# Optimization experiments

Measured on AMD Instinct MI355X. Metric: run time of the kernel, lower is better.

The kernel has to match this reference:

```python
"""Hybrid bidirectional encoder block (Hymba-style parallel head groups).

One trunk layer = RMSNorm -> single combined input projection whose columns are
partitioned between (A) a bidirectional S5 diagonal state-space group and (B) a
multi-head latent attention group (DeepSeek-V3 style, low-rank compressed q and kv,
decoupled rotary key), each group RMS-normalised, concatenated, single output
projection, residual add; then RMSNorm -> squared-ReLU MLP -> residual add.
A final RMSNorm follows the stack.

Inputs:  x_prompt (BATCH, SEQ, D_MODEL), x_sample (DEC_BATCH, DEC_SEQ, D_MODEL)
Outputs: (y_prompt (BATCH, SEQ, D_MODEL), y_sample (DEC_BATCH, DEC_SEQ, D_MODEL))
"""
import math
import jax, jax.numpy as jnp
from jax import lax

D_MODEL = 1024
BATCH = 8
SEQ = 4096
DEPTH = 1
DEC_BATCH = 1
DEC_SEQ = 16384

N_HEADS = 8
QK_NOPE = 64
QK_ROPE = 32
V_DIM = 64
Q_RANK = 256
KV_RANK = 128
ATTN_W = N_HEADS * V_DIM
Q_BLOCK = 128
ROPE_THETA = 10000.0
SSM_W = D_MODEL // 2
SSM_GROUP = 16
SSM_GROUPS = SSM_W // SSM_GROUP
SSM_STATE = 64
N_DIR = 2
DT_MIN = 1e-3
DT_MAX = 1e-1
IN_W = Q_RANK + KV_RANK + QK_ROPE + SSM_W
MIX_W = ATTN_W + SSM_W
D_FF = 4 * D_MODEL
EPS = 1e-6


def rms_norm(x, g):
    xf = x.astype(jnp.float32)
    y = xf * lax.rsqrt(jnp.mean(xf * xf, axis=-1, keepdims=True) + EPS)
    return (y * g.astype(jnp.float32)).astype(x.dtype)


def rope_tables(length):
    pos = jnp.arange(length, dtype=jnp.float32)
    inv = ROPE_THETA ** (-jnp.arange(0, QK_ROPE, 2, dtype=jnp.float32) / QK_ROPE)
    ang = pos[:, None] * inv[None, :]
    return jnp.cos(ang), jnp.sin(ang)


def apply_rope(x, cos, sin):
    half = QK_ROPE // 2
    xf = x.astype(jnp.float32)
    x1, x2 = xf[..., :half], xf[..., half:]
    return jnp.concatenate([x1 * cos - x2 * sin, x2 * cos + x1 * sin], axis=-1).astype(x.dtype)


def mla_attention(c_q, c_kv, k_rope_raw, q_norm_g, w_uq, kv_norm_g, w_ukv):
    b, l, _ = c_q.shape
    q = (rms_norm(c_q, q_norm_g) @ w_uq).reshape(b, l, N_HEADS, QK_NOPE + QK_ROPE)
    kv = (rms_norm(c_kv, kv_norm_g) @ w_ukv).reshape(b, l, N_HEADS, QK_NOPE + V_DIM)
    k_nope, v = kv[..., :QK_NOPE], kv[..., QK_NOPE:]
    cos, sin = rope_tables(l)
    q_rope = apply_rope(q[..., QK_NOPE:], cos[:, None, :], sin[:, None, :])
    k_rope = apply_rope(k_rope_raw, cos, sin)
    q = jnp.concatenate([q[..., :QK_NOPE], q_rope], axis=-1)
    k = jnp.concatenate(
        [k_nope, jnp.broadcast_to(k_rope[:, :, None, :], (b, l, N_HEADS, QK_ROPE))], axis=-1)
    scale = 1.0 / math.sqrt(QK_NOPE + QK_ROPE)
    nb = l // Q_BLOCK
    q_blocks = q.reshape(b, nb, Q_BLOCK, N_HEADS, QK_NOPE + QK_ROPE).transpose(1, 0, 2, 3, 4)

    def attend(qb):
        s = jnp.einsum('bqhd,bkhd->bhqk', qb, k).astype(jnp.float32) * scale
        p = jax.nn.softmax(s, axis=-1).astype(v.dtype)
        return jnp.einsum('bhqk,bkhd->bqhd', p, v)

    o = lax.map(attend, q_blocks)
    return o.transpose(1, 0, 2, 3, 4).reshape(b, l, ATTN_W)


def _ssm_combine(left, right):
    a1, b1 = left
    a2, b2 = right
    return a1 * a2, a2 * b1 + b2


def s5_bidirectional_glu(u, lam_re, lam_im, log_dt, b_re, b_im, c_re, c_im, d_skip, w_glu, b_glu):
    bsz, l, _ = u.shape
    ug = u.astype(jnp.float32).reshape(bsz, l, SSM_GROUPS, SSM_GROUP)
    uc = ug.astype(jnp.complex64)
    y = jnp.zeros_like(ug)
    for d in range(N_DIR):
        lam = lax.complex(lam_re[d].astype(jnp.float32), lam_im[d].astype(jnp.float32))
        dt = jnp.exp(log_dt[d].astype(jnp.float32))[:, None]
        a_bar = jnp.exp(lam * dt)
        b_mat = lax.complex(b_re[d].astype(jnp.float32), b_im[d].astype(jnp.float32))
        c_mat = lax.complex(c_re[d].astype(jnp.float32), c_im[d].astype(jnp.float32))
        b_bar = ((a_bar - 1.0) / lam)[..., None] * b_mat
        bu = jnp.einsum('blgh,gnh->blgn', uc, b_bar)
        a_seq = jnp.broadcast_to(a_bar, bu.shape)
        _, states = lax.associative_scan(_ssm_combine, (a_seq, bu), axis=1, reverse=(d == 1))
        y = y + jnp.real(jnp.einsum('blgn,ghn->blgh', states, c_mat))
    y = y + d_skip.astype(jnp.float32).reshape(SSM_GROUPS, SSM_GROUP) * ug
    y = y.reshape(bsz, l, SSM_W).astype(u.dtype)
    g = jax.nn.gelu(y)
    return g * jax.nn.sigmoid(g @ w_glu + b_glu)


def encoder_layer(x, norm1_g, w_in, q_norm_g, w_uq, kv_norm_g, w_ukv,
                  lam_re, lam_im, log_dt, b_re, b_im, c_re, c_im, d_skip, w_glu, b_glu,
                  attn_out_g, ssm_out_g, w_out, norm2_g, w_mlp1, w_mlp2):
    h = rms_norm(x, norm1_g)
    proj = h @ w_in
    c_q, c_kv, k_rope, u = jnp.split(
        proj, [Q_RANK, Q_RANK + KV_RANK, Q_RANK + KV_RANK + QK_ROPE], axis=-1)
    a = mla_attention(c_q, c_kv, k_rope, q_norm_g, w_uq, kv_norm_g, w_ukv)
    s = s5_bidirectional_glu(u, lam_re, lam_im, log_dt, b_re, b_im, c_re, c_im,
                             d_skip, w_glu, b_glu)
    mixed = jnp.concatenate([rms_norm(a, attn_out_g), rms_norm(s, ssm_out_g)], axis=-1)
    x = x + mixed @ w_out
    h = rms_norm(x, norm2_g)
    x = x + jnp.square(jax.nn.relu(h @ w_mlp1)) @ w_mlp2
    return x


def trunk(x, norm1_g, w_in, q_norm_g, w_uq, kv_norm_g, w_ukv,
          lam_re, lam_im, log_dt, b_re, b_im, c_re, c_im, d_skip, w_glu, b_glu,
          attn_out_g, ssm_out_g, w_out, norm2_g, w_mlp1, w_mlp2, final_g):
    for i in range(DEPTH):
        x = encoder_layer(x, norm1_g[i], w_in[i], q_norm_g[i], w_uq[i], kv_norm_g[i], w_ukv[i],
                          lam_re[i], lam_im[i], log_dt[i], b_re[i], b_im[i], c_re[i], c_im[i],
                          d_skip[i], w_glu[i], b_glu[i], attn_out_g[i], ssm_out_g[i], w_out[i],
                          norm2_g[i], w_mlp1[i], w_mlp2[i])
    return rms_norm(x, final_g)


def setup_inputs(seed: int = 0) -> dict:
    key = jax.random.key(seed)
    ks = jax.random.split(key, 32)
    f32 = jnp.float32

    def nrm(k, shape, scale):
        return jax.random.normal(k, shape, f32) * scale

    def gain(k, shape):
        return 1.0 + 0.02 * jax.random.normal(k, shape, f32)

    G, N, H = SSM_GROUPS, SSM_STATE, SSM_GROUP
    lam_re = -0.5 + 0.01 * jax.random.normal(ks[8], (DEPTH, N_DIR, G, N), f32)
    lam_im = math.pi * jnp.arange(N, dtype=f32) + 0.01 * jax.random.normal(ks[9], (DEPTH, N_DIR, G, N), f32)
    log_dt = jax.random.uniform(ks[10], (DEPTH, N_DIR, G), f32,
                                minval=math.log(DT_MIN), maxval=math.log(DT_MAX))
    return {
        "x_prompt": jax.random.normal(ks[0], (BATCH, SEQ, D_MODEL), f32),
        "x_sample": jax.random.normal(ks[1], (DEC_BATCH, DEC_SEQ, D_MODEL), f32),
        "norm1_g": gain(ks[2], (DEPTH, D_MODEL)),
        "w_in": nrm(ks[3], (DEPTH, D_MODEL, IN_W), D_MODEL ** -0.5),
        "q_norm_g": gain(ks[4], (DEPTH, Q_RANK)),
        "w_uq": nrm(ks[5], (DEPTH, Q_RANK, N_HEADS * (QK_NOPE + QK_ROPE)), Q_RANK ** -0.5),
        "kv_norm_g": gain(ks[6], (DEPTH, KV_RANK)),
        "w_ukv": nrm(ks[7], (DEPTH, KV_RANK, N_HEADS * (QK_NOPE + V_DIM)), KV_RANK ** -0.5),
        "lam_re": lam_re,
        "lam_im": lam_im,
        "log_dt": log_dt,
        "b_re": nrm(ks[11], (DEPTH, N_DIR, G, N, H), (2.0 * H) ** -0.5),
        "b_im": nrm(ks[12], (DEPTH, N_DIR, G, N, H), (2.0 * H) ** -0.5),
        "c_re": nrm(ks[13], (DEPTH, N_DIR, G, H, N), (2.0 * N) ** -0.5),
        "c_im": nrm(ks[14], (DEPTH, N_DIR, G, H, N), (2.0 * N) ** -0.5),
        "d_skip": nrm(ks[15], (DEPTH, SSM_W), 1.0),
        "w_glu": nrm(ks[16], (DEPTH, SSM_W, SSM_W), SSM_W ** -0.5),
        "b_glu": nrm(ks[17], (DEPTH, SSM_W), 0.01),
        "attn_out_g": gain(ks[18], (DEPTH, ATTN_W)),
        "ssm_out_g": gain(ks[19], (DEPTH, SSM_W)),
        "w_out": nrm(ks[20], (DEPTH, MIX_W, D_MODEL), MIX_W ** -0.5),
        "norm2_g": gain(ks[21], (DEPTH, D_MODEL)),
        "w_mlp1": nrm(ks[22], (DEPTH, D_MODEL, D_FF), D_MODEL ** -0.5),
        "w_mlp2": nrm(ks[23], (DEPTH, D_FF, D_MODEL), D_FF ** -0.5),
        "final_g": gain(ks[24], (D_MODEL,)),
    }


def reference(x_prompt, x_sample, norm1_g, w_in, q_norm_g, w_uq, kv_norm_g, w_ukv,
              lam_re, lam_im, log_dt, b_re, b_im, c_re, c_im, d_skip, w_glu, b_glu,
              attn_out_g, ssm_out_g, w_out, norm2_g, w_mlp1, w_mlp2, final_g):
    y_prompt = trunk(x_prompt, norm1_g, w_in, q_norm_g, w_uq, kv_norm_g, w_ukv,
                     lam_re, lam_im, log_dt, b_re, b_im, c_re, c_im, d_skip, w_glu, b_glu,
                     attn_out_g, ssm_out_g, w_out, norm2_g, w_mlp1, w_mlp2, final_g)
    y_sample = trunk(x_sample, norm1_g, w_in, q_norm_g, w_uq, kv_norm_g, w_ukv,
                     lam_re, lam_im, log_dt, b_re, b_im, c_re, c_im, d_skip, w_glu, b_glu,
                     attn_out_g, ssm_out_g, w_out, norm2_g, w_mlp1, w_mlp2, final_g)
    return (y_prompt, y_sample)
```

## Files before the change

### kernel.hip

```cpp
#include <hip/hip_runtime.h>
#include <cstdint>
#include <cstdio>

typedef unsigned short bf16_t;
typedef short bf16x8 __attribute__((ext_vector_type(8)));
typedef float f32x4 __attribute__((ext_vector_type(4)));
typedef float f32x2 __attribute__((ext_vector_type(2)));
typedef unsigned u32x4 __attribute__((ext_vector_type(4)));
typedef unsigned u32x2 __attribute__((ext_vector_type(2)));
#define LAS __attribute__((address_space(3)))

constexpr int DM = 1024, M_TOK = 49152, M_PROMPT = 32768, SEQ_P = 4096, SEQ_S = 16384;
constexpr int NH = 8, DQK = 96, DNOPE = 64, DROPE = 32, DV = 64, QR = 256, KVR = 128;
constexpr int SSMW = 512, NG = 32, GH = 16, NS = 64, DFF = 4096, INW = 928;
constexpr int CT = 16, NCHUNK = M_TOK / CT;
constexpr float EPS = 1e-6f;
constexpr float QSCALE = 0.10206207261596575f * 1.4426950408889634f;

constexpr size_t MiB = 1u << 20;
constexpr size_t WS_CTL = 0;
constexpr size_t WS_WIN = 1 * MiB;
constexpr size_t WS_WUQ = 3 * MiB;
constexpr size_t WS_WUKV = 3 * MiB + 384 * 1024;
constexpr size_t WS_WGLU = 4 * MiB;
constexpr size_t WS_WOUT = 5 * MiB;
constexpr size_t WS_W1 = 7 * MiB;
constexpr size_t WS_W2 = 15 * MiB;
constexpr size_t WS_MQ = 23 * MiB;
constexpr size_t WS_SP = 31 * MiB;
constexpr size_t WS_ROPE = 35 * MiB;
constexpr size_t WS_STAT = 37 * MiB;
constexpr size_t WS_AT = 39 * MiB;
constexpr size_t WS_PROJ = 40 * MiB;
constexpr size_t WS_UA = 88 * MiB;
constexpr size_t WS_XB = 184 * MiB;
constexpr size_t WS_MIX = 312 * MiB;
constexpr size_t WS_END = 408 * MiB;
enum { ST_RSTD1 = 0, ST_SSQ = 1, ST_SSKV = 2, ST_SSA = 3, ST_SSS = 4, ST_SSX1 = 5, ST_SSX2 = 6 };

struct Params {
    const float* in[25];
    float* out;
    unsigned char* ws;
    int ph_lo, ph_hi;
};

__device__ __forceinline__ unsigned f2bf(float f) { unsigned u = __builtin_bit_cast(unsigned, f); return (u + 0x7fffu + ((u >> 16) & 1u)) >> 16; }
__device__ __forceinline__ unsigned pk2(float lo, float hi) { return f2bf(lo) | (f2bf(hi) << 16); }
__device__ __forceinline__ float bf2f(unsigned short b) { return __builtin_bit_cast(float, (unsigned)b << 16); }
__device__ __forceinline__ void store8bf(bf16_t* p, f32x4 a, f32x4 b) {
    u32x4 w; w.x = pk2(a[0], a[1]); w.y = pk2(a[2], a[3]); w.z = pk2(b[0], b[1]); w.w = pk2(b[2], b[3]); *(u32x4*)p = w;
}
__device__ __forceinline__ void load8bf(const bf16_t* p, f32x4& a, f32x4& b) {
    const u32x4 w = *(const u32x4*)p;
    a[0] = __builtin_bit_cast(float, w.x << 16); a[1] = __builtin_bit_cast(float, w.x & 0xffff0000u);
// ... 91 lines not shown
};
struct EpiOut {
    const float* xp; const float* xs; const float* ssq_s; float* x1; bf16_t* x1b; float* ssq_x1;
    __device__ __forceinline__ float* ssq(int) const { return ssq_x1; }
    __device__ __forceinline__ float operator()(int row, int col, f32x4 v0, f32x4 v1) const {
        const float r = rsqrtf(ssq_s[row] * (1.f / 512) + EPS);
        const float* xr = (row < M_PROMPT ? xp + (size_t)row * DM : xs + (size_t)(row - M_PROMPT) * DM) + col;
        v0 = *(const f32x4*)xr + v0 * r; v1 = *(const f32x4*)(xr + 4) + v1 * r;
        float* o = x1 + (size_t)row * DM + col; *(f32x4*)o = v0; *(f32x4*)(o + 4) = v1;
        store8bf(x1b + (size_t)row * DM + col, v0, v1); return sumsq8(v0, v1);
    }
};
struct EpiMlp1 {
    const float* ssq_x1; bf16_t* hb; int r0, pad;
    __device__ __forceinline__ float* ssq(int) const { return nullptr; }
    __device__ __forceinline__ float operator()(int row, int col, f32x4 v0, f32x4 v1) const {
        const float r = rsqrtf(ssq_x1[r0 + row] * (1.f / DM) + EPS);
#pragma unroll
        for (int i = 0; i < 4; ++i) { float a = fmaxf(v0[i] * r, 0.f), b = fmaxf(v1[i] * r, 0.f); v0[i] = a * a; v1[i] = b * b; }
        store8bf(hb + (size_t)row * DFF + col, v0, v1); return 0.f;
    }
};
struct EpiMlp2 {
    float* x; float* ssq_x2; int r0, pad;
    __device__ __forceinline__ float* ssq(int) const { return ssq_x2; }
    __device__ __forceinline__ float operator()(int row, int col, f32x4 v0, f32x4 v1) const {
        float* o = x + (size_t)row * DM + col;
        v0 = *(const f32x4*)o + v0; v1 = *(const f32x4*)(o + 4) + v1;
        *(f32x4*)o = v0; *(f32x4*)(o + 4) = v1; return sumsq8(v0, v1);
    }
};


namespace pg8 {
constexpr int BM = 256, BK = 64, HALF = 128, HTB = HALF * BK * 2, STAGE_BYTES = 8 * HTB, NXCD = 8, WGM = 8;
__host__ __device__ __forceinline__ int lds_byte(int r, int c) { const int st = (r >> 4) * 2 + (c >> 5), rr = r & 15, cc = c & 31, ob = rr * 64 + cc * 2; return st * 1024 + (ob ^ (((ob >> 9) & 1) << 5)); }
__host__ __device__ __forceinline__ void stage_rc(int b, int& R, int& C) { const int st = b / 1024, sb = b % 1024, swz = sb ^ (((sb >> 9) & 1) << 5); R = (st >> 1) * 16 + swz / 64; C = (st & 1) * 32 + (swz % 64) / 2; }
struct Unit { int pm, pn; };
struct Gemm { const bf16_t* A; const bf16_t* Bt; int M, N, K, lda, ldb, a_pn_off, resc_t; const float* ssa; const float* sss; };
struct StaticOrder {
    int nM, nN, nwg, G, c;
    __device__ void init(int M, int N, int G_, int c_) { nM = M / BM; nN = N / BM; nwg = nM * nN; G = G_; c = c_; }
    __device__ bool next(int i, Unit& u) const {
        const long L = (long)i * G + c; if (L >= nwg) return false;
        int wgid = (int)L; { const int q = nwg / NXCD, r = nwg % NXCD, xcd = wgid % NXCD, off = wgid / NXCD; wgid = (xcd < r ? xcd * (q + 1) : r * (q + 1) + (xcd - r) * q) + off; }
        const int nig = WGM * nN, gid = wgid / nig, fm = gid * WGM, gsz = (nM - fm) < WGM ? (nM - fm) : WGM;
        u.pm = fm + ((wgid % nig) % gsz); u.pn = (wgid % nig) / gsz; return true;
    }
};
template <class E> struct EpiW {
    E e;
// ... 384 lines not shown
                MQ[((size_t)g * 256 + rr) * 512 + 256 + s] = (bf16_t)f2bf(part == 0 ? v.r : -v.i);
            }
            {
                const int j = rr >> 4, hp = rr & 15;
                const cpx a = cmul(apow(lr, li, dt, (float)(dir == 0 ? CT - 1 - j : j)), bfac(lr, li, dt));
                const size_t bi_ = ((size_t)(dir * NG + g) * NS + n) * GH + hp;
                const cpx v = cmul(a, {b_re[bi_], b_im[bi_]});
                SP[((size_t)g * 256 + s) * 256 + rr] = (bf16_t)f2bf(part == 0 ? v.r : v.i);
            }
        }
        for (int i = gw * 64 + lane; i < 2 * NG * NS; i += NGW * 64) {
            const float lr = lam_re[i], li = lam_im[i], dt = expf(log_dt[i >> 6]);
            const cpx a = apow(lr, li, dt, (float)CT); AT[2 * i] = a.r; AT[2 * i + 1] = a.i;
        }
    }
}


namespace att {
using s16x4 = __attribute__((ext_vector_type(4))) short;
using f32x16 = __attribute__((ext_vector_type(16))) float;
constexpr int QBLK = 32, KVBLK = 64;
constexpr int SHM_V = KVBLK * DV * 2, SHM_K = KVBLK * 256;
constexpr int OFF_V = 0, OFF_K = 2 * SHM_V, OFF_WS = 2 * SHM_V + 2 * SHM_K;
constexpr float THRL = 8.f;
#define KSWZ(row, colB) ((row) * 256 + ((colB) ^ (((row) & 7) << 4)))
#define SBAR() __builtin_amdgcn_sched_barrier(0)
__device__ __forceinline__ int crow(int r, int hi) { return (r & 3) + 8 * (r >> 2) + 4 * hi; }
__device__ __forceinline__ unsigned cvtpk(float lo, float hi) { unsigned r; asm volatile("v_cvt_pk_bf16_f32 %0, %1, %2" : "=v"(r) : "v"(lo), "v"(hi)); return r; }
__device__ __forceinline__ void partialSM(f32x16& p0, f32x16& p1, float& m_reg, float& alpha) {
    float pmax = p0[0];
#pragma unroll
    for (int r = 1; r < 16; ++r) pmax = fmaxf(pmax, p0[r]);
#pragma unroll
    for (int r = 0; r < 16; ++r) pmax = fmaxf(pmax, p1[r]);
    { auto rr = __builtin_amdgcn_permlane32_swap(__float_as_uint(pmax), __float_as_uint(pmax), false, false); pmax = fmaxf(__uint_as_float(rr[0]), __uint_as_float(rr[1])); }
    float mn;
    if (__builtin_expect(__all(pmax - m_reg <= THRL), 1)) { mn = m_reg; alpha = 1.f; }
    else { mn = fmaxf(m_reg, pmax); alpha = __builtin_amdgcn_exp2f(m_reg - mn); m_reg = mn; }
#pragma unroll
    for (int r = 0; r < 16; ++r) { p0[r] -= mn; p1[r] -= mn; }
#pragma unroll
    for (int r = 0; r < 16; ++r) p0[r] = __builtin_amdgcn_exp2f(p0[r]);
}
__device__ __forceinline__ void finishSM(f32x16& p0, f32x16& p1, float alpha, float& l_reg, bf16x8& pa0, bf16x8& pa1, bf16x8& pa2, bf16x8& pa3) {
#pragma unroll
    for (int r = 0; r < 16; ++r) p1[r] = __builtin_amdgcn_exp2f(p1[r]);
// ... 37 lines not shown
}
__device__ __forceinline__ void attn_unit(const bf16_t* __restrict__ Q, const bf16_t* __restrict__ K, const bf16_t* __restrict__ V, bf16_t* __restrict__ MIX, float* __restrict__ ssq_a,
                                          int row0, int h, int s0, int seq, LAS unsigned char* lds) {
    int tid = threadIdx.x; asm volatile("" : "+v"(tid));
    const int wid = tid >> 6, lane = tid & 63, r32 = lane & 31, hi = lane >> 5;
    LAS unsigned char* V_lds = lds + OFF_V; LAS unsigned char* K_lds = lds + OFF_K;
    LAS float* wsf = (LAS float*)(lds + OFF_WS) + wid * 64; LAS float* li_l = wsf; LAS float* al_l = wsf + 32;
    float m_reg = -1e30f, l_reg = 0; f32x16 o[2] = {}; bf16x8 qr[DQK / 16];
    const bf16_t* Qw = Q + (size_t)(row0 + wid * QBLK + r32) * 768 + h * DQK + hi * 8;
#pragma unroll
    for (int d0 = 0; d0 < DQK / 16; ++d0) qr[d0] = *(const bf16x8*)(Qw + d0 * 16);
    const bf16_t* Kh = K + (size_t)s0 * 768 + h * DQK; const bf16_t* Vh = V + (size_t)s0 * 512 + h * DV;
    const int kr0 = tid / 12, kc0 = tid % 12, kr1 = (512 + tid) / 12, kc1 = (512 + tid) % 12, vr = tid >> 3, vc = tid & 7;
    const bool k2 = tid < 256;
    const int kst0 = KSWZ(kr0, kc0 * 16), kst1 = KSWZ(kr1, kc1 * 16), vst = v_st(vr, vc * 8);
    const bf16_t* kg0 = Kh + (size_t)kr0 * 768 + kc0 * 8; const bf16_t* kg1 = Kh + (size_t)kr1 * 768 + kc1 * 8; const bf16_t* vg = Vh + (size_t)vr * 512 + vc * 8;
    const int vb0 = (int)(unsigned)(uintptr_t)V_lds + v_rd_base(lane);
    struct { bf16x8 k0, k1, v; } sr_[2];
#define SLOAD(i, kk0) do { sr_[i].k0 = *(const bf16x8*)(kg0 + (size_t)(kk0) * 768); if (k2) sr_[i].k1 = *(const bf16x8*)(kg1 + (size_t)(kk0) * 768); sr_[i].v = *(const bf16x8*)(vg + (size_t)(kk0) * 512); } while (0)
#define SWRITE(b, i) do { *(LAS bf16x8*)(V_lds + (b) * SHM_V + vst) = sr_[i].v; *(LAS bf16x8*)(K_lds + (b) * SHM_K + kst0) = sr_[i].k0; if (k2) *(LAS bf16x8*)(K_lds + (b) * SHM_K + kst1) = sr_[i].k1; } while (0)
#define RESC(a) do { if (__any((a) < 1.f)) { if (hi == 0) al_l[r32] = (a); asm volatile("s_waitcnt lgkmcnt(0)" ::: "memory"); \
    _Pragma("unroll") for (int d = 0; d < 2; ++d) _Pragma("unroll") for (int r = 0; r < 16; ++r) o[d][r] *= al_l[crow(r, hi)]; } } while (0)
    f32x16 pA0, pA1, pB0, pB1; float alA, alB; bf16x8 pa0, pa1, pa2, pa3; const int NT = seq / KVBLK;
    SLOAD(0, 0); SWRITE(0, 0); __syncthreads();
    qkt(pA0, pA1, K_lds, qr, r32, hi); partialSM(pA0, pA1, m_reg, alA);
    SLOAD(1, KVBLK); SLOAD(0, 2 * KVBLK);
    SWRITE(1, 1); __syncthreads();
    for (int j = 1; j + 1 < NT; j += 2) {
        SBAR(); qkt(pB0, pB1, K_lds + SHM_K, qr, r32, hi);
        finishSM(pA0, pA1, alA, l_reg, pa0, pa1, pa2, pa3); SBAR();
        SLOAD(1, (j + 2) * KVBLK); SBAR();
        pv_one<0>(o[0], vb0, pa0, pa1, pa2, pa3); pv_one<1>(o[1], vb0, pa0, pa1, pa2, pa3); partialSM(pB0, pB1, m_reg, alB);
        __syncthreads(); SWRITE(0, 0);
        RESC(alB); __syncthreads();
        SBAR(); qkt(pA0, pA1, K_lds, qr, r32, hi);
        finishSM(pB0, pB1, alB, l_reg, pa0, pa1, pa2, pa3); SBAR();
        if (j + 3 < NT) SLOAD(0, (j + 3) * KVBLK); SBAR();
        pv_one<0>(o[0], vb0 + SHM_V, pa0, pa1, pa2, pa3); pv_one<1>(o[1], vb0 + SHM_V, pa0, pa1, pa2, pa3); partialSM(pA0, pA1, m_reg, alA);
        __syncthreads(); SWRITE(1, 1);
        RESC(alA); __syncthreads();
    }
    SBAR(); qkt(pB0, pB1, K_lds + SHM_K, qr, r32, hi);
    finishSM(pA0, pA1, alA, l_reg, pa0, pa1, pa2, pa3); SBAR();
    pv_one<0>(o[0], vb0, pa0, pa1, pa2, pa3); pv_one<1>(o[1], vb0, pa0, pa1, pa2, pa3); partialSM(pB0, pB1, m_reg, alB);
    __syncthreads(); RESC(alB);
    finishSM(pB0, pB1, alB, l_reg, pa0, pa1, pa2, pa3); SBAR();
    pv_one<0>(o[0], vb0 + SHM_V, pa0, pa1, pa2, pa3); pv_one<1>(o[1], vb0 + SHM_V, pa0, pa1, pa2, pa3);
    if (hi == 0) li_l[r32] = l_reg; asm volatile("s_waitcnt lgkmcnt(0)" ::: "memory");
    bf16_t* Ow = MIX + (size_t)(row0 + wid * QBLK) * 1024 + h * DV;
#pragma unroll
    for (int r = 0; r < 16; ++r) { const int orow = crow(r, hi); const float rl = __builtin_amdgcn_rcpf(li_l[orow]);
        const float a = o[0][r] * rl, b = o[1][r] * rl;
        Ow[(size_t)orow * 1024 + r32] = (bf16_t)f2bf(a); Ow[(size_t)orow * 1024 + 32 + r32] = (bf16_t)f2bf(b);
        float ss = a * a + b * b;
        ss += __shfl_xor(ss, 1); ss += __shfl_xor(ss, 2); ss += __shfl_xor(ss, 4); ss += __shfl_xor(ss, 8); ss += __shfl_xor(ss, 16);
        if (r32 == 0) atomicAdd(ssq_a + row0 + wid * QBLK + orow, ss); }
    __syncthreads();
#undef SLOAD
#undef SWRITE
#undef RESC
}
__device__ __forceinline__ void attn_phase(const bf16_t* Q, const bf16_t* K, const bf16_t* V, bf16_t* MIX, float* ssq_a, int vcu, int G, LAS unsigned char* lds) {
    constexpr int NU = 512 + 1024;
    const int nmine = (G == 256) ? 6 : (NU - vcu + G - 1) / G;
#pragma unroll 1
    for (int i = 0; i < nmine; ++i) {
        int u;
        if (G == 256) { const int x = vcu >> 5, l = vcu & 31; u = (i < 2) ? x * 64 + l + 32 * i : 512 + (8 * x) * 16 + (i - 2) * 32 + l; }
        else u = vcu + i * G;
        int row0, h, s0, seq;
        if (u < 512) { row0 = M_PROMPT + (u & 63) * 256; h = u >> 6; s0 = M_PROMPT; seq = SEQ_S; }
        else { const int pu = u - 512, bh = pu >> 4, qb = pu & 15, b = bh >> 3; h = bh & 7; s0 = b * SEQ_P; row0 = s0 + qb * 256; seq = SEQ_P; }
        attn_unit(Q, K, V, MIX, ssq_a, row0, h, s0, seq, lds);
    }
}
#undef KSWZ
#undef SBAR
}

__device__ __forceinline__ void ssm_scan(const float* __restrict__ LST, bf16_t* __restrict__ UA, const float* __restrict__ AT, int vb, int tid) {
    const int r = vb * (NWAVES * 64) + tid;
    if (r >= 9 * 4096) return;
    const int sq = r >> 12, rem = r & 4095, dir = rem >> 11, g = (rem >> 6) & 31, n = rem & 63;
    const int s0 = sq < 8 ? sq * SEQ_P : M_PROMPT, len = sq < 8 ? SEQ_P : SEQ_S, nch = len / CT, c0 = s0 / CT;
    const float ar = AT[2 * ((dir * NG + g) * NS + n)], ai = AT[2 * ((dir * NG + g) * NS + n) + 1];
    const size_t off = (size_t)g * 256 + dir * 128 + n;
    const int step = dir == 0 ? 1 : -1; int c = dir == 0 ? c0 : c0 + nch - 1;
    float xr = 0.f, xi = 0.f;
    float lr[16], li[16];
#pragma unroll
    for (int k = 0; k < 16; ++k) { const float* lp = LST + (size_t)(c + k * step) * 8192 + off; lr[k] = lp[0]; li[k] = lp[64]; }
    for (int b = 0; b < nch; b += 16) {
        float nr[16], ni[16];
        const bool more = b + 16 < nch;
#pragma unroll
        for (int k = 0; k < 16; ++k) { const float* lp = LST + (size_t)(c + (more ? (16 + k) * step : 0)) * 8192 + off; nr[k] = lp[0]; ni[k] = lp[64]; }
#pragma unroll
        for (int k = 0; k < 16; ++k) {
            bf16_t* up = UA + (size_t)(c + k * step) * 16384 + g * 512 + 256 + dir * 128 + n;
            up[0] = (bf16_t)f2bf(xr); up[64] = (bf16_t)f2bf(xi);
            const float tr = ar * xr - ai * xi + lr[k], ti = ar * xi + ai * xr + li[k]; xr = tr; xi = ti;
        }
#pragma unroll
        for (int k = 0; k < 16; ++k) { lr[k] = nr[k]; li[k] = ni[k]; }
        c += 16 * step;
    }
}

#define XB_TMO      128
#define XB_XCNT(j)  (256  + 64 * (j))
#define XB_XSUB(j)  (1280 + 64 * (j))
#define XB_XGEN(j)  (2304 + 64 * (j))
#define XB_TOP      3328
#define XB_TOPGEN   3392
#define XCD_BAR_WORDS 3456
#define XB_SPIN_CAP (1u << 22)
__device__ __forceinline__ unsigned xb_ld(unsigned* p)              { return __hip_atomic_load(p, __ATOMIC_RELAXED, __HIP_MEMORY_SCOPE_AGENT); }
__device__ __forceinline__ unsigned xb_add(unsigned* p, unsigned v) { return __hip_atomic_fetch_add(p, v, __ATOMIC_RELAXED, __HIP_MEMORY_SCOPE_AGENT); }
__device__ __forceinline__ unsigned xb_xcc_id() { return (unsigned)__builtin_amdgcn_s_getreg((3 << 11) | 20) & 0xFu; }
#define XB_SPIN(cond, bar) do { unsigned _sp = 0; while (cond) { __builtin_amdgcn_s_sleep(1); \
    if ((++_sp & 255u) == 0u) { if (xb_ld(&(bar)[XB_TMO])) break; if (_sp > XB_SPIN_CAP) { atomicAdd(&(bar)[XB_TMO], 1u); break; } } } } while (0)
struct XcdBarrier { unsigned* bar; unsigned x; volatile LAS unsigned* st; };
__device__ __forceinline__ XcdBarrier xcd_barrier_post(unsigned* bar, volatile LAS unsigned* st) {
    XcdBarrier b; b.bar = bar; b.x = xb_xcc_id(); b.st = st;
    if (threadIdx.x == 0) (void)xb_add(&bar[XB_XCNT(b.x)], 1u);
    return b;
}
__device__ __forceinline__ void xcd_barrier_complete(unsigned* bar, unsigned x, unsigned& nloc, unsigned& nx) {
// ... 19 lines not shown
        if (nloc == 0u) { xcd_barrier_complete(bar, b.x, nloc, nx); b.st[0] = nloc; b.st[1] = nx; }
        const unsigned old = xb_add(&bar[XB_XSUB(b.x)], 1u);
        const unsigned gen = old / nloc;
        if (old + 1u == (gen + 1u) * nloc) {
            __builtin_amdgcn_fence(__ATOMIC_RELEASE, "agent");
            asm volatile("s_waitcnt vmcnt(0)" ::: "memory");
            const unsigned og = xb_add(&bar[XB_TOP], 1u);
            const unsigned tg = og / nx;
            if (og + 1u == (tg + 1u) * nx) xb_add(&bar[XB_TOPGEN], 1u);
            else XB_SPIN(xb_ld(&bar[XB_TOPGEN]) == tg, bar);
            __builtin_amdgcn_fence(__ATOMIC_ACQUIRE, "agent");
            xb_add(&bar[XB_XGEN(b.x)], 1u);
            asm volatile("s_waitcnt vmcnt(0)" ::: "memory");
        } else {
            XB_SPIN(xb_ld(&bar[XB_XGEN(b.x)]) == gen, bar);
            __builtin_amdgcn_fence(__ATOMIC_ACQUIRE, "agent");
            asm volatile("s_waitcnt vmcnt(0)" ::: "memory");
        }
    }
    __syncthreads();
}

constexpr int LDS_BYTES = 147456, MISC_OFF = 131072 + 320;
constexpr int N_PHASES = 14;
constexpr int CW_BAR = 4096;
__global__ void __launch_bounds__(NWAVES * 64, 2) mega(Params p) {
    extern __shared__ __attribute__((aligned(16))) unsigned char lds_raw[];
    LAS unsigned char* lds = (LAS unsigned char*)lds_raw;
    const int G = gridDim.x, bx = blockIdx.x, tid = threadIdx.x;
    const int vcu = (G % 8 == 0) ? (bx % 8) * (G / 8) + bx / 8 : bx;
    unsigned char* ws = p.ws;
    volatile LAS unsigned* MISC = (volatile LAS unsigned*)(lds + MISC_OFF);
    for (int u = tid; u < (LDS_BYTES - 131072) / 4; u += NWAVES * 64) ((LAS unsigned*)(lds + 131072))[u] = 0u;
    __syncthreads();
    const int lo = p.ph_lo, hi = p.ph_hi;
    XcdBarrier bar; bar.bar = (unsigned*)(ws + WS_CTL) + CW_BAR; bar.x = 0; bar.st = nullptr;
    if (hi - lo > 1) bar = xcd_barrier_post((unsigned*)(ws + WS_CTL) + CW_BAR, MISC + 8);
#ifndef PH_MASK
#define PH_MASK 0xFFFFu
#endif
#define IN(k) (((PH_MASK >> (k)) & 1u) && lo <= (k) && (k) < hi)
#define SEAM(k) do { if (IN(k) && IN((k) + 1)) xcd_barrier(bar); } while (0)
    float* stat = (float*)(ws + WS_STAT);
    const float* cosT = (const float*)(ws + WS_ROPE); const float* sinT = cosT + SEQ_S * 16;
    bf16_t* PROJ = (bf16_t*)(ws + WS_PROJ); bf16_t* GB = (bf16_t*)(ws + WS_PROJ); bf16_t* UA = (bf16_t*)(ws + WS_UA); bf16_t* X1B = (bf16_t*)(ws + WS_UA);
    bf16_t* XB = (bf16_t*)(ws + WS_XB); float* LST = (float*)(ws + WS_XB); bf16_t* HB = (bf16_t*)(ws + WS_XB); bf16_t* MIX = (bf16_t*)(ws + WS_MIX);
    bf16_t* Qb = (bf16_t*)p.out; bf16_t* Kb = Qb + (size_t)M_TOK * 768; bf16_t* Vb = Kb + (size_t)M_TOK * 768;

    if (IN(0)) { prologue(p, lds, vcu, G); } SEAM(0);
    if (IN(1)) { EpiProj e{stat + ST_RSTD1 * M_TOK, PROJ, UA, cosT, sinT, stat + ST_SSQ * M_TOK, stat + ST_SSKV * M_TOK};
        pg8::run_gemm(lds, XB, 1024, 0, (const bf16_t*)(ws + WS_WIN), 1024, M_TOK, 1024, 1024, e, G, bx); } SEAM(1);
    if (IN(2)) {
#ifndef P2SEL
#define P2SEL 7
#endif
        if (P2SEL & 1) { EpiQ e{stat + ST_SSQ * M_TOK, Qb, cosT, sinT}; pg8::run_gemm(lds, PROJ, 512, 0, (const bf16_t*)(ws + WS_WUQ), 256, M_TOK, 768, 256, e, G, bx); }
        if (P2SEL & 2) { EpiKV e{stat + ST_SSKV * M_TOK, PROJ, Kb, Vb}; pg8::run_gemm(lds, PROJ + 256, 512, 0, (const bf16_t*)(ws + WS_WUKV), 128, M_TOK, 1024, 128, e, G, bx); }
        if (P2SEL & 4) { EpiLst e{LST}; pg8::run_gemm(lds, UA, 16384, 512, (const bf16_t*)(ws + WS_SP), 256, NCHUNK, 8192, 256, e, G, bx); }
    } SEAM(2);
    if (IN(3)) { ssm_scan(LST, UA, (const float*)(ws + WS_AT), vcu, tid); att::attn_phase(Qb, Kb, Vb, MIX, stat + ST_SSA * M_TOK, vcu, G, lds); } SEAM(3);
    if (IN(4)) { EpiSsmOut e{GB}; pg8::run_gemm(lds, UA, 16384, 512, (const bf16_t*)(ws + WS_MQ), 512, NCHUNK, 8192, 512, e, G, bx); } SEAM(4);
    if (IN(5)) { EpiGlu e{GB, p.in[17], MIX, stat + ST_SSS * M_TOK}; pg8::run_gemm(lds, GB, 512, 0, (const bf16_t*)(ws + WS_WGLU), 512, M_TOK, 512, 512, e, G, bx); } SEAM(5);
    if (IN(6)) { EpiOut e{p.in[0], p.in[1], stat + ST_SSS * M_TOK, p.out, X1B, stat + ST_SSX1 * M_TOK};
        pg8::run_gemm(lds, MIX, 1024, 0, (const bf16_t*)(ws + WS_WOUT), 1024, M_TOK, 1024, 1024, e, G, bx, 8, stat + ST_SSA * M_TOK, stat + ST_SSS * M_TOK); } SEAM(6);
#pragma unroll 1
    for (int th = 0; th < 3; ++th) {
        const int r0 = th * 16384;
        if (IN(7 + 2 * th)) { EpiMlp1 e{stat + ST_SSX1 * M_TOK, HB, r0, 0};
            pg8::run_gemm(lds, X1B + (size_t)r0 * DM, 1024, 0, (const bf16_t*)(ws + WS_W1), 1024, 16384, 4096, 1024, e, G, bx); } SEAM(7 + 2 * th);
        if (IN(8 + 2 * th)) { EpiMlp2 e{p.out + (size_t)r0 * DM, stat + ST_SSX2 * M_TOK + r0, r0, 0};
            pg8::run_gemm(lds, HB, 4096, 0, (const bf16_t*)(ws + WS_W2), 4096, 16384, 1024, 4096, e, G, bx); } SEAM(8 + 2 * th);
    }
    if (IN(13)) final_norm_rows(p.out, stat + ST_SSX2 * M_TOK, p.in[24], vcu * NWAVES + (tid >> 6), G * NWAVES, tid & 63);
#undef IN
#undef SEAM
}

extern "C" void kernel_launch(void* const* d_in, const int* in_sizes, int n_in, void* d_out, int out_size, void* d_ws, size_t ws_size, hipStream_t stream) {
    static int ok = 0;
    if (ok == 0) {
        if (n_in != 25 || out_size != M_TOK * DM || ws_size < WS_END) { fprintf(stderr, "kernel_launch: unexpected shapes n_in %d out %d ws %zu\n", n_in, out_size, ws_size); ok = -1; return; }
        if (hipFuncSetAttribute((const void*)mega, hipFuncAttributeMaxDynamicSharedMemorySize, LDS_BYTES) != hipSuccess) { fprintf(stderr, "kernel_launch: LDS attribute failed\n"); ok = -1; return; }
        ok = 1;
    }
    if (ok < 0) return;
    Params p{};
    for (int i = 0; i < 25; ++i) p.in[i] = (const float*)d_in[i];
    p.out = (float*)d_out; p.ws = (unsigned char*)d_ws;
    unsigned char* ws = (unsigned char*)d_ws;
    float* stat = (float*)(ws + WS_STAT);
    const float* cosT = (const float*)(ws + WS_ROPE); const float* sinT = cosT + SEQ_S * 16;
    bf16_t* PROJ = (bf16_t*)(ws + WS_PROJ); bf16_t* GB = (bf16_t*)(ws + WS_PROJ); bf16_t* UA = (bf16_t*)(ws + WS_UA); bf16_t* X1B = (bf16_t*)(ws + WS_UA);
    bf16_t* XB = (bf16_t*)(ws + WS_XB); float* YB = (float*)(ws + WS_XB); bf16_t* HB = (bf16_t*)(ws + WS_XB); bf16_t* MIX = (bf16_t*)(ws + WS_MIX);
    bf16_t* Qb = (bf16_t*)d_out; bf16_t* Kb = Qb + (size_t)M_TOK * 768; bf16_t* Vb = Kb + (size_t)M_TOK * 768;
    (void)hipMemsetAsync(ws + WS_CTL, 0, 1 * MiB, stream);
#define MEGA(a, b) do { p.ph_lo = (a); p.ph_hi = (b); hipLaunchKernelGGL(mega, dim3(256), dim3(512), LDS_BYTES, stream, p); } while (0)
    MEGA(0, N_PHASES);
#undef MEGA
}
```

Measured before the change: 2.970 ms.

## Split SSM scan into segmented two-pass scan, triple-buffer attention KV, add probe scaffolding

The sequential SSM chunk scan is split into a first pass that scans 256-chunk segments independently (12 items instead of 9, so the long sample sequence is broken into four segments) and a second pass that propagates segment-end carries with closed-form powers of A and adds them into UA. The second pass runs in the same phase as attention. The attention KV loop moves from two to three LDS slots with rotating indices, which drops one __syncthreads per half-iteration and prefetches further ahead. A probe mechanism (PROBE_MASK, dry-run repetitions) is also added; it is disabled by default but raises the workspace requirement. Costs include an extra grid-wide phase and a bf16 read-modify-write of the carry correction, which adds rounding.

```diff
diff --git a/kernel.hip b/kernel.hip
--- a/kernel.hip
+++ b/kernel.hip
@@ -31,6 +31,7 @@
 constexpr size_t WS_ROPE = 35 * MiB;
 constexpr size_t WS_STAT = 37 * MiB;
 constexpr size_t WS_AT = 39 * MiB;
+constexpr size_t WS_ESEG = 39 * MiB + 64 * 1024;
 constexpr size_t WS_PROJ = 40 * MiB;
 constexpr size_t WS_UA = 88 * MiB;
 constexpr size_t WS_XB = 184 * MiB;
@@ -168,11 +169,11 @@
     }
 };
 struct EpiMlp2 {
-    float* x; float* ssq_x2; int r0, pad;
+    const float* xin; float* xout; float* ssq_x2; int r0, pad;
     __device__ __forceinline__ float* ssq(int) const { return ssq_x2; }
     __device__ __forceinline__ float operator()(int row, int col, f32x4 v0, f32x4 v1) const {
-        float* o = x + (size_t)row * DM + col;
-        v0 = *(const f32x4*)o + v0; v1 = *(const f32x4*)(o + 4) + v1;
+        const float* i = xin + (size_t)row * DM + col; float* o = xout + (size_t)row * DM + col;
+        v0 = *(const f32x4*)i + v0; v1 = *(const f32x4*)(i + 4) + v1;
         *(f32x4*)o = v0; *(f32x4*)(o + 4) = v1; return sumsq8(v0, v1);
     }
 };
@@ -603,7 +604,7 @@
 using f32x16 = __attribute__((ext_vector_type(16))) float;
 constexpr int QBLK = 32, KVBLK = 64;
 constexpr int SHM_V = KVBLK * DV * 2, SHM_K = KVBLK * 256;
-constexpr int OFF_V = 0, OFF_K = 2 * SHM_V, OFF_WS = 2 * SHM_V + 2 * SHM_K;
+constexpr int NSLOT = 3, OFF_V = 0, OFF_K = NSLOT * SHM_V, OFF_WS = NSLOT * (SHM_V + SHM_K);
 constexpr float THRL = 8.f;
 #define KSWZ(row, colB) ((row) * 256 + ((colB) ^ (((row) & 7) << 4)))
 #define SBAR() __builtin_amdgcn_sched_barrier(0)
@@ -687,30 +688,31 @@
 #define RESC(a) do { if (__any((a) < 1.f)) { if (hi == 0) al_l[r32] = (a); asm volatile("s_waitcnt lgkmcnt(0)" ::: "memory"); \
     _Pragma("unroll") for (int d = 0; d < 2; ++d) _Pragma("unroll") for (int r = 0; r < 16; ++r) o[d][r] *= al_l[crow(r, hi)]; } } while (0)
     f32x16 pA0, pA1, pB0, pB1; float alA, alB; bf16x8 pa0, pa1, pa2, pa3; const int NT = seq / KVBLK;
-    SLOAD(0, 0); SWRITE(0, 0); __syncthreads();
+    int sp = 0, sc = 0, sn = 1;
+#define ROT() do { sp = sc; sc = sn; sn = (sn == NSLOT - 1) ? 0 : sn + 1; } while (0)
+    SLOAD(0, 0); SWRITE(0, 0); SLOAD(1, KVBLK); SLOAD(0, 2 * KVBLK); __syncthreads();
     qkt(pA0, pA1, K_lds, qr, r32, hi); partialSM(pA0, pA1, m_reg, alA);
-    SLOAD(1, KVBLK); SLOAD(0, 2 * KVBLK);
-    SWRITE(1, 1); __syncthreads();
+    SWRITE(1, 1); SLOAD(1, 3 * KVBLK); __syncthreads();
+    ROT();
     for (int j = 1; j + 1 < NT; j += 2) {
-        SBAR(); qkt(pB0, pB1, K_lds + SHM_K, qr, r32, hi);
+        SBAR(); qkt(pB0, pB1, K_lds + sc * SHM_K, qr, r32, hi);
         finishSM(pA0, pA1, alA, l_reg, pa0, pa1, pa2, pa3); SBAR();
-        SLOAD(1, (j + 2) * KVBLK); SBAR();
-        pv_one<0>(o[0], vb0, pa0, pa1, pa2, pa3); pv_one<1>(o[1], vb0, pa0, pa1, pa2, pa3); partialSM(pB0, pB1, m_reg, alB);
-        __syncthreads(); SWRITE(0, 0);
-        RESC(alB); __syncthreads();
-        SBAR(); qkt(pA0, pA1, K_lds, qr, r32, hi);
+        SWRITE(sn, 0); if (j + 3 < NT) SLOAD(0, (j + 3) * KVBLK); SBAR();
+        pv_one<0>(o[0], vb0 + sp * SHM_V, pa0, pa1, pa2, pa3); pv_one<1>(o[1], vb0 + sp * SHM_V, pa0, pa1, pa2, pa3); partialSM(pB0, pB1, m_reg, alB);
+        RESC(alB); __syncthreads(); ROT();
+        SBAR(); qkt(pA0, pA1, K_lds + sc * SHM_K, qr, r32, hi);
         finishSM(pB0, pB1, alB, l_reg, pa0, pa1, pa2, pa3); SBAR();
-        if (j + 3 < NT) SLOAD(0, (j + 3) * KVBLK); SBAR();
-        pv_one<0>(o[0], vb0 + SHM_V, pa0, pa1, pa2, pa3); pv_one<1>(o[1], vb0 + SHM_V, pa0, pa1, pa2, pa3); partialSM(pA0, pA1, m_reg, alA);
-        __syncthreads(); SWRITE(1, 1);
-        RESC(alA); __syncthreads();
-    }
-    SBAR(); qkt(pB0, pB1, K_lds + SHM_K, qr, r32, hi);
+        if (j + 2 < NT) { SWRITE(sn, 1); if (j + 4 < NT) SLOAD(1, (j + 4) * KVBLK); } SBAR();
+        pv_one<0>(o[0], vb0 + sp * SHM_V, pa0, pa1, pa2, pa3); pv_one<1>(o[1], vb0 + sp * SHM_V, pa0, pa1, pa2, pa3); partialSM(pA0, pA1, m_reg, alA);
+        RESC(alA); __syncthreads(); ROT();
+    }
+    SBAR(); qkt(pB0, pB1, K_lds + sc * SHM_K, qr, r32, hi);
     finishSM(pA0, pA1, alA, l_reg, pa0, pa1, pa2, pa3); SBAR();
-    pv_one<0>(o[0], vb0, pa0, pa1, pa2, pa3); pv_one<1>(o[1], vb0, pa0, pa1, pa2, pa3); partialSM(pB0, pB1, m_reg, alB);
-    __syncthreads(); RESC(alB);
+    pv_one<0>(o[0], vb0 + sp * SHM_V, pa0, pa1, pa2, pa3); pv_one<1>(o[1], vb0 + sp * SHM_V, pa0, pa1, pa2, pa3); partialSM(pB0, pB1, m_reg, alB);
+    RESC(alB);
     finishSM(pB0, pB1, alB, l_reg, pa0, pa1, pa2, pa3); SBAR();
-    pv_one<0>(o[0], vb0 + SHM_V, pa0, pa1, pa2, pa3); pv_one<1>(o[1], vb0 + SHM_V, pa0, pa1, pa2, pa3);
+    pv_one<0>(o[0], vb0 + sc * SHM_V, pa0, pa1, pa2, pa3); pv_one<1>(o[1], vb0 + sc * SHM_V, pa0, pa1, pa2, pa3);
+#undef ROT
     if (hi == 0) li_l[r32] = l_reg; asm volatile("s_waitcnt lgkmcnt(0)" ::: "memory");
     bf16_t* Ow = MIX + (size_t)(row0 + wid * QBLK) * 1024 + h * DV;
 #pragma unroll
@@ -743,32 +745,45 @@
 #undef SBAR
 }
 
-__device__ __forceinline__ void ssm_scan(const float* __restrict__ LST, bf16_t* __restrict__ UA, const float* __restrict__ AT, int vb, int tid) {
+__device__ __forceinline__ void ssm_scan1(const float* __restrict__ LST, bf16_t* __restrict__ UA, const float* __restrict__ AT, float* __restrict__ ESEG, int vb, int tid) {
     const int r = vb * (NWAVES * 64) + tid;
-    if (r >= 9 * 4096) return;
-    const int sq = r >> 12, rem = r & 4095, dir = rem >> 11, g = (rem >> 6) & 31, n = rem & 63;
-    const int s0 = sq < 8 ? sq * SEQ_P : M_PROMPT, len = sq < 8 ? SEQ_P : SEQ_S, nch = len / CT, c0 = s0 / CT;
+    if (r >= 12 * 4096) return;
+    const int item = r >> 12, rem = r & 4095, dir = rem >> 11, g = (rem >> 6) & 31, n = rem & 63;
+    const int c0 = item * 256;
     const float ar = AT[2 * ((dir * NG + g) * NS + n)], ai = AT[2 * ((dir * NG + g) * NS + n) + 1];
     const size_t off = (size_t)g * 256 + dir * 128 + n;
-    const int step = dir == 0 ? 1 : -1; int c = dir == 0 ? c0 : c0 + nch - 1;
+    const int step = dir == 0 ? 1 : -1; const int c = dir == 0 ? c0 : c0 + 255;
     float xr = 0.f, xi = 0.f;
-    float lr[16], li[16];
-#pragma unroll
-    for (int k = 0; k < 16; ++k) { const float* lp = LST + (size_t)(c + k * step) * 8192 + off; lr[k] = lp[0]; li[k] = lp[64]; }
-    for (int b = 0; b < nch; b += 16) {
-        float nr[16], ni[16];
-        const bool more = b + 16 < nch;
-#pragma unroll
-        for (int k = 0; k < 16; ++k) { const float* lp = LST + (size_t)(c + (more ? (16 + k) * step : 0)) * 8192 + off; nr[k] = lp[0]; ni[k] = lp[64]; }
-#pragma unroll
-        for (int k = 0; k < 16; ++k) {
-            bf16_t* up = UA + (size_t)(c + k * step) * 16384 + g * 512 + 256 + dir * 128 + n;
-            up[0] = (bf16_t)f2bf(xr); up[64] = (bf16_t)f2bf(xi);
+    const float* lp = LST + (size_t)c * 8192 + off;
+    bf16_t* up = UA + (size_t)c * 16384 + g * 512 + 256 + dir * 128 + n;
+#pragma unroll 1
+    for (int b = 0; b < 256; b += 64) {
+        int st = step; asm volatile("" : "+v"(st));
+        const long ls = (long)st * 8192, us = (long)st * 16384;
+        float lr[64], li[64];
+#pragma unroll
+        for (int k = 0; k < 64; ++k) { lr[k] = lp[0]; li[k] = lp[64]; lp += ls; }
+#pragma unroll
+        for (int k = 0; k < 64; ++k) {
+            up[0] = (bf16_t)f2bf(xr); up[64] = (bf16_t)f2bf(xi); up += us;
             const float tr = ar * xr - ai * xi + lr[k], ti = ar * xi + ai * xr + li[k]; xr = tr; xi = ti;
         }
-#pragma unroll
-        for (int k = 0; k < 16; ++k) { lr[k] = nr[k]; li[k] = ni[k]; }
-        c += 16 * step;
+    }
+    if (item >= 8) { float* e = ESEG + ((size_t)(item - 8) * 4096 + rem) * 2; e[0] = xr; e[1] = xi; }
+}
+__device__ __forceinline__ void ssm_scan2(bf16_t* __restrict__ UA, const float* __restrict__ ESEG, const float* lam_re, const float* lam_im, const float* log_dt, int gtid, int nthr) {
+    for (int i = gtid; i < 768 * 4096; i += nthr) {
+        const int rem = i & 4095, cc = i >> 12, dir = rem >> 11, g = (rem >> 6) & 31, n = rem & 63;
+        const int q = cc >> 8, j = cc & 255, k = dir == 0 ? q + 1 : q;
+        const int pi = (dir * NG + g) * NS + n;
+        const float lr = lam_re[pi], li = lam_im[pi], dt = expf(log_dt[dir * NG + g]);
+        const cpx A = apow(lr, li, dt, (float)(CT * 256));
+        cpx carry = {0.f, 0.f};
+        if (dir == 0) { for (int kk = 0; kk < k; ++kk) { const float* e = ESEG + ((size_t)kk * 4096 + rem) * 2; const cpx t = cmul(A, carry); carry = {t.r + e[0], t.i + e[1]}; } }
+        else { for (int kk = 3; kk > k; --kk) { const float* e = ESEG + ((size_t)kk * 4096 + rem) * 2; const cpx t = cmul(A, carry); carry = {t.r + e[0], t.i + e[1]}; } }
+        const cpx f = cmul(apow(lr, li, dt, (float)(CT * (dir == 0 ? j : 255 - j))), carry);
+        bf16_t* up = UA + (size_t)(2048 + k * 256 + j) * 16384 + g * 512 + 256 + dir * 128 + n;
+        up[0] = (bf16_t)f2bf(bf2f(up[0]) + f.r); up[64] = (bf16_t)f2bf(bf2f(up[64]) + f.i);
     }
 }
 
@@ -834,7 +849,8 @@
 }
 
 constexpr int LDS_BYTES = 147456, MISC_OFF = 131072 + 320;
-constexpr int N_PHASES = 14;
+constexpr int N_PHASES = 15;
+constexpr unsigned PROBE_MASK = 0u;
 constexpr int CW_BAR = 4096;
 __global__ void __launch_bounds__(NWAVES * 64, 2) mega(Params p) {
     extern __shared__ __attribute__((aligned(16))) unsigned char lds_raw[];
@@ -859,31 +875,36 @@
     bf16_t* XB = (bf16_t*)(ws + WS_XB); float* LST = (float*)(ws + WS_XB); bf16_t* HB = (bf16_t*)(ws + WS_XB); bf16_t* MIX = (bf16_t*)(ws + WS_MIX);
     bf16_t* Qb = (bf16_t*)p.out; bf16_t* Kb = Qb + (size_t)M_TOK * 768; bf16_t* Vb = Kb + (size_t)M_TOK * 768;
 
-    if (IN(0)) { prologue(p, lds, vcu, G); } SEAM(0);
-    if (IN(1)) { EpiProj e{stat + ST_RSTD1 * M_TOK, PROJ, UA, cosT, sinT, stat + ST_SSQ * M_TOK, stat + ST_SSKV * M_TOK};
-        pg8::run_gemm(lds, XB, 1024, 0, (const bf16_t*)(ws + WS_WIN), 1024, M_TOK, 1024, 1024, e, G, bx); } SEAM(1);
-    if (IN(2)) {
-#ifndef P2SEL
-#define P2SEL 7
-#endif
-        if (P2SEL & 1) { EpiQ e{stat + ST_SSQ * M_TOK, Qb, cosT, sinT}; pg8::run_gemm(lds, PROJ, 512, 0, (const bf16_t*)(ws + WS_WUQ), 256, M_TOK, 768, 256, e, G, bx); }
-        if (P2SEL & 2) { EpiKV e{stat + ST_SSKV * M_TOK, PROJ, Kb, Vb}; pg8::run_gemm(lds, PROJ + 256, 512, 0, (const bf16_t*)(ws + WS_WUKV), 128, M_TOK, 1024, 128, e, G, bx); }
-        if (P2SEL & 4) { EpiLst e{LST}; pg8::run_gemm(lds, UA, 16384, 512, (const bf16_t*)(ws + WS_SP), 256, NCHUNK, 8192, 256, e, G, bx); }
-    } SEAM(2);
-    if (IN(3)) { ssm_scan(LST, UA, (const float*)(ws + WS_AT), vcu, tid); att::attn_phase(Qb, Kb, Vb, MIX, stat + ST_SSA * M_TOK, vcu, G, lds); } SEAM(3);
-    if (IN(4)) { EpiSsmOut e{GB}; pg8::run_gemm(lds, UA, 16384, 512, (const bf16_t*)(ws + WS_MQ), 512, NCHUNK, 8192, 512, e, G, bx); } SEAM(4);
-    if (IN(5)) { EpiGlu e{GB, p.in[17], MIX, stat + ST_SSS * M_TOK}; pg8::run_gemm(lds, GB, 512, 0, (const bf16_t*)(ws + WS_WGLU), 512, M_TOK, 512, 512, e, G, bx); } SEAM(5);
-    if (IN(6)) { EpiOut e{p.in[0], p.in[1], stat + ST_SSS * M_TOK, p.out, X1B, stat + ST_SSX1 * M_TOK};
-        pg8::run_gemm(lds, MIX, 1024, 0, (const bf16_t*)(ws + WS_WOUT), 1024, M_TOK, 1024, 1024, e, G, bx, 8, stat + ST_SSA * M_TOK, stat + ST_SSS * M_TOK); } SEAM(6);
+#define REPS(k) for (int rep = ((PROBE_MASK >> (k)) & 1u) ? 0 : 1; rep < 2; ++rep)
+#define DRYBAR() do { if (rep == 0) xcd_barrier(bar); } while (0)
+#define SQ(st_) (rep == 0 ? stat + 7 * M_TOK : stat + (st_) * M_TOK)
+    if (IN(0)) REPS(0) { prologue(p, lds, vcu, G); DRYBAR(); } SEAM(0);
+    if (IN(1)) REPS(1) { EpiProj e{stat + ST_RSTD1 * M_TOK, PROJ, UA, cosT, sinT, SQ(ST_SSQ), SQ(ST_SSKV)};
+        pg8::run_gemm(lds, XB, 1024, 0, (const bf16_t*)(ws + WS_WIN), 1024, M_TOK, 1024, 1024, e, G, bx); DRYBAR(); } SEAM(1);
+    if (IN(2)) REPS(2) {
+        { EpiQ e{stat + ST_SSQ * M_TOK, Qb, cosT, sinT}; pg8::run_gemm(lds, PROJ, 512, 0, (const bf16_t*)(ws + WS_WUQ), 256, M_TOK, 768, 256, e, G, bx); }
+        { EpiKV e{stat + ST_SSKV * M_TOK, PROJ, Kb, Vb}; pg8::run_gemm(lds, PROJ + 256, 512, 0, (const bf16_t*)(ws + WS_WUKV), 128, M_TOK, 1024, 128, e, G, bx); }
+        { EpiLst e{LST}; pg8::run_gemm(lds, UA, 16384, 512, (const bf16_t*)(ws + WS_SP), 256, NCHUNK, 8192, 256, e, G, bx); }
+        DRYBAR(); } SEAM(2);
+    if (IN(3)) REPS(3) { ssm_scan1(LST, UA, (const float*)(ws + WS_AT), (float*)(ws + WS_ESEG), vcu, tid); DRYBAR(); } SEAM(3);
+    if (IN(4)) REPS(4) { if (rep == 1) ssm_scan2(UA, (const float*)(ws + WS_ESEG), p.in[8], p.in[9], p.in[10], vcu * (NWAVES * 64) + tid, G * NWAVES * 64);
+        att::attn_phase(Qb, Kb, Vb, MIX, SQ(ST_SSA), vcu, G, lds); DRYBAR(); } SEAM(4);
+    if (IN(5)) REPS(5) { EpiSsmOut e{GB}; pg8::run_gemm(lds, UA, 16384, 512, (const bf16_t*)(ws + WS_MQ), 512, NCHUNK, 8192, 512, e, G, bx); DRYBAR(); } SEAM(5);
+    if (IN(6)) REPS(6) { EpiGlu e{GB, p.in[17], MIX, SQ(ST_SSS)}; pg8::run_gemm(lds, GB, 512, 0, (const bf16_t*)(ws + WS_WGLU), 512, M_TOK, 512, 512, e, G, bx); DRYBAR(); } SEAM(6);
+    if (IN(7)) REPS(7) { EpiOut e{p.in[0], p.in[1], stat + ST_SSS * M_TOK, p.out, X1B, SQ(ST_SSX1)};
+        pg8::run_gemm(lds, MIX, 1024, 0, (const bf16_t*)(ws + WS_WOUT), 1024, M_TOK, 1024, 1024, e, G, bx, 8, stat + ST_SSA * M_TOK, stat + ST_SSS * M_TOK); DRYBAR(); } SEAM(7);
 #pragma unroll 1
     for (int th = 0; th < 3; ++th) {
         const int r0 = th * 16384;
-        if (IN(7 + 2 * th)) { EpiMlp1 e{stat + ST_SSX1 * M_TOK, HB, r0, 0};
-            pg8::run_gemm(lds, X1B + (size_t)r0 * DM, 1024, 0, (const bf16_t*)(ws + WS_W1), 1024, 16384, 4096, 1024, e, G, bx); } SEAM(7 + 2 * th);
-        if (IN(8 + 2 * th)) { EpiMlp2 e{p.out + (size_t)r0 * DM, stat + ST_SSX2 * M_TOK + r0, r0, 0};
-            pg8::run_gemm(lds, HB, 4096, 0, (const bf16_t*)(ws + WS_W2), 4096, 16384, 1024, 4096, e, G, bx); } SEAM(8 + 2 * th);
-    }
-    if (IN(13)) final_norm_rows(p.out, stat + ST_SSX2 * M_TOK, p.in[24], vcu * NWAVES + (tid >> 6), G * NWAVES, tid & 63);
+        if (IN(8 + 2 * th)) REPS(8) { EpiMlp1 e{stat + ST_SSX1 * M_TOK, HB, r0, 0};
+            pg8::run_gemm(lds, X1B + (size_t)r0 * DM, 1024, 0, (const bf16_t*)(ws + WS_W1), 1024, 16384, 4096, 1024, e, G, bx); DRYBAR(); } SEAM(8 + 2 * th);
+        if (IN(9 + 2 * th)) REPS(9) { EpiMlp2 e{p.out + (size_t)r0 * DM, rep == 0 ? (float*)(ws + WS_END) : p.out + (size_t)r0 * DM, (rep == 0 ? stat + 7 * M_TOK : stat + ST_SSX2 * M_TOK) + r0, r0, 0};
+            pg8::run_gemm(lds, HB, 4096, 0, (const bf16_t*)(ws + WS_W2), 4096, 16384, 1024, 4096, e, G, bx); DRYBAR(); } SEAM(9 + 2 * th);
+    }
+    if (IN(14)) final_norm_rows(p.out, stat + ST_SSX2 * M_TOK, p.in[24], vcu * NWAVES + (tid >> 6), G * NWAVES, tid & 63);
+#undef REPS
+#undef DRYBAR
+#undef SQ
 #undef IN
 #undef SEAM
 }
@@ -891,7 +912,7 @@
 extern "C" void kernel_launch(void* const* d_in, const int* in_sizes, int n_in, void* d_out, int out_size, void* d_ws, size_t ws_size, hipStream_t stream) {
     static int ok = 0;
     if (ok == 0) {
-        if (n_in != 25 || out_size != M_TOK * DM || ws_size < WS_END) { fprintf(stderr, "kernel_launch: unexpected shapes n_in %d out %d ws %zu\n", n_in, out_size, ws_size); ok = -1; return; }
+        if (n_in != 25 || out_size != M_TOK * DM || ws_size < WS_END + 64 * MiB) { fprintf(stderr, "kernel_launch: unexpected shapes n_in %d out %d ws %zu\n", n_in, out_size, ws_size); ok = -1; return; }
         if (hipFuncSetAttribute((const void*)mega, hipFuncAttributeMaxDynamicSharedMemorySize, LDS_BYTES) != hipSuccess) { fprintf(stderr, "kernel_launch: LDS attribute failed\n"); ok = -1; return; }
         ok = 1;
     }
```

After: 2.876 ms. 3.2% less time.
